# Kernel tuning notes

Measured on AMD Instinct MI355X. Metric: run time of the kernel, lower is better.

## Reference

```python
"""One inference step of a hybrid diffusion / flow-matching backbone (DEPTH layers, shared weights for two request groups).

Each layer: adaLN-modulated parameter-free LayerNorm -> parallel token mixers on the same input
(A: short gated conv mixer, B: bidirectional chunked GLA) from ONE combined input projection,
each branch projected to D_MODEL, merged with per-channel sigmoid gates, ONE output projection,
DeepNorm post-LN residual; then adaLN-modulated PEER product-key expert channel mixer, DeepNorm post-LN.
Context tokens (modulated by c_ctx) read only context; latent tokens (modulated by c) read latent plus
context through the GLA scan states (each latent scan starts from its direction's final context state).

Inputs:
  x_prompt  (BATCH, SEQ, D_MODEL)         context tokens of new requests
  x_sample  (DEC_BATCH, DEC_SEQ, D_MODEL) noisy latent tokens (grid width GRID_W)
  state_gla (DEC_BATCH, DEPTH, 2, GLA_HEADS, DK_HEAD, DV_HEAD) cached final context GLA states
            (axis 2: 0 = forward scan, 1 = backward scan) for PAST_LEN context tokens
  c         (DEC_BATCH, D_MODEL) conditioning vectors; c_ctx (D_MODEL,) context modulation vector
  then the layer weights (stacked over DEPTH).
Returns the tuple (y_prompt, y_sample, new_state_gla):
  y_prompt      (BATCH, SEQ, D_MODEL)
  y_sample      (DEC_BATCH, DEC_SEQ, D_MODEL)
  new_state_gla (BATCH, DEPTH, 2, GLA_HEADS, DK_HEAD, DV_HEAD)
"""
import jax, jax.numpy as jnp
from jax import lax
import numpy as np

D_MODEL = 2048
BATCH = 16
SEQ = 256
DEPTH = 2
DEC_BATCH = 8
DEC_SEQ = 4096

GRID_W = 64
D_CONV = D_MODEL // 2
CONV_W = 3
GLA_HEADS = 4
D_K = D_MODEL // 2
D_V = D_MODEL
DK_HEAD = D_K // GLA_HEADS
DV_HEAD = D_V // GLA_HEADS
GK_RANK = 16
GATE_NORM = 16.0
LOG_DECAY_MIN = -1.0
GLA_CHUNK = 64
N_KEYS = 128
N_EXPERTS = N_KEYS * N_KEYS
PEER_HEADS = 8
PEER_DK = 256
PEER_TOPK = 16
PEER_BLOCK = 128
N_ADA = 6
D_IN = 3 * D_CONV + 2 * D_K + 2 * D_V + 2 * GK_RANK + 2 * D_MODEL
ALPHA = (2.0 * DEPTH) ** 0.25
BETA = (8.0 * DEPTH) ** -0.25
LN_EPS = 1e-5


def layer_norm(x, gain=None, bias=None):
    xf = x.astype(jnp.float32)
    mu = jnp.mean(xf, axis=-1, keepdims=True)
    var = jnp.mean(jnp.square(xf - mu), axis=-1, keepdims=True)
    y = (xf - mu) * lax.rsqrt(var + LN_EPS)
    if gain is not None:
        y = y * gain.astype(jnp.float32) + bias.astype(jnp.float32)
    return y.astype(x.dtype)


def conv3(u, w, axis):
    n = u.shape[axis]
    pad = [(1, 1) if a == axis else (0, 0) for a in range(u.ndim)]
    up = jnp.pad(u, pad)
    return (lax.slice_in_dim(up, 0, n, axis=axis) * w[0]
            + lax.slice_in_dim(up, 1, n + 1, axis=axis) * w[1]
            + lax.slice_in_dim(up, 2, n + 2, axis=axis) * w[2])


def conv_latent(u, w):
    B, T, C = u.shape
    rows = T // GRID_W
    g = u.reshape(B, rows, GRID_W, C)
    half = C // 2
    gh = conv3(g[..., :half], w[:, :half], axis=2)
    gv = conv3(g[..., half:], w[:, half:], axis=1)
    return jnp.concatenate([gh, gv], axis=-1).reshape(B, T, C)


def to_heads(t):
    B, T, W = t.shape
    return t.reshape(B, T, GLA_HEADS, W // GLA_HEADS).transpose(0, 2, 1, 3)


def gla_chunked(q, k, v, g, s0):
    out_dtype = v.dtype
    B, H, T, dk = q.shape
    dv = v.shape[-1]
    n = T // GLA_CHUNK
    f32 = jnp.float32
    q = q.astype(f32).reshape(B, H, n, GLA_CHUNK, dk)
    k = k.astype(f32).reshape(B, H, n, GLA_CHUNK, dk)
    v = v.astype(f32).reshape(B, H, n, GLA_CHUNK, dv)
    b = jnp.cumsum(g.astype(f32).reshape(B, H, n, GLA_CHUNK, dk), axis=3)
    b_last = b[:, :, :, -1:, :]
    qe = q * jnp.exp(b)
    ke = k * jnp.exp(-b)
    kd = k * jnp.exp(b_last - b)
    tril = jnp.tril(jnp.ones((GLA_CHUNK, GLA_CHUNK), dtype=bool))
    att = jnp.where(tril, jnp.einsum('bhncd,bhnsd->bhncs', qe, ke), 0.0)
    o_intra = jnp.einsum('bhncs,bhnse->bhnce', att, v)
    decay = jnp.exp(b_last[:, :, :, 0, :])

    def step(S, xs):
        qe_c, kd_c, v_c, dl = xs
        o_c = jnp.einsum('bhcd,bhde->bhce', qe_c, S)
        S = S * dl[..., :, None] + jnp.einsum('bhcd,bhce->bhde', kd_c, v_c)
        return S, o_c

    xs = (jnp.moveaxis(qe, 2, 0), jnp.moveaxis(kd, 2, 0), jnp.moveaxis(v, 2, 0), jnp.moveaxis(decay, 2, 0))
    S, o_inter = lax.scan(step, s0.astype(f32), xs)
    o = (o_intra + jnp.moveaxis(o_inter, 0, 2)).reshape(B, H, T, dv)
    return o.astype(out_dtype), S


def parallel_mixer(h, latent, s_f0, s_b0, w_in, w_conv, w_a, w_gk_up, b_gk, w_gla_norm, w_b, w_o):
    B, T, _ = h.shape
    z = h @ w_in
    sizes = (D_CONV, D_CONV, D_CONV, D_K, D_K, D_V, D_V, GK_RANK, GK_RANK, D_MODEL, D_MODEL)
    cb, cc, cx, q, k, v, r, lf, lb, ga, gb = jnp.split(z, np.cumsum(sizes)[:-1].tolist(), axis=-1)
    u = cc * cx
    u = conv_latent(u, w_conv) if latent else conv3(u, w_conv, axis=1)
    y_a = (cb * u) @ w_a
    g_f = jnp.maximum(jax.nn.log_sigmoid((lf @ w_gk_up[0] + b_gk[0]).astype(jnp.float32)) / GATE_NORM, LOG_DECAY_MIN)
    g_b = jnp.maximum(jax.nn.log_sigmoid((lb @ w_gk_up[1] + b_gk[1]).astype(jnp.float32)) / GATE_NORM, LOG_DECAY_MIN)
    qh = to_heads(q * (DK_HEAD ** -0.5))
    kh = to_heads(k)
    vh = to_heads(v)
    o_f, s_f = gla_chunked(qh, kh, vh, to_heads(g_f), s_f0)
    flip = lambda t: jnp.flip(t, axis=2)
    o_b, s_b = gla_chunked(flip(qh), flip(kh), flip(vh), flip(to_heads(g_b)), s_b0)
    o = (o_f + flip(o_b)).astype(jnp.float32)
    o = o * lax.rsqrt(jnp.mean(jnp.square(o), axis=-1, keepdims=True) + LN_EPS)
    o = o * w_gla_norm.reshape(GLA_HEADS, 1, DV_HEAD).astype(jnp.float32)
    o = o.astype(h.dtype).transpose(0, 2, 1, 3).reshape(B, T, D_V) * jax.nn.silu(r)
    y_b = o @ w_b
    y = jax.nn.sigmoid(ga) * y_a + jax.nn.sigmoid(gb) * y_b
    return y @ w_o, s_f, s_b


def peer_ffn(h, w_pq, sub_keys, w_u, w_v):
    B, T, D = h.shape
    xb = h.reshape(-1, PEER_BLOCK, D)

    def block(x):
        qq = (x @ w_pq).reshape(PEER_BLOCK, PEER_HEADS, 2, PEER_DK // 2)
        s1 = jnp.einsum('phd,nd->phn', qq[:, :, 0], sub_keys[0])
        s2 = jnp.einsum('phd,nd->phn', qq[:, :, 1], sub_keys[1])
        v1, i1 = lax.top_k(s1, PEER_TOPK)
        v2, i2 = lax.top_k(s2, PEER_TOPK)
        cand = (v1[..., :, None] + v2[..., None, :]).reshape(PEER_BLOCK, PEER_HEADS, PEER_TOPK * PEER_TOPK)
        sv, si = lax.top_k(cand, PEER_TOPK)
        e1 = jnp.take_along_axis(i1, si // PEER_TOPK, axis=-1)
        e2 = jnp.take_along_axis(i2, si % PEER_TOPK, axis=-1)
        idx = e1 * N_KEYS + e2
        gate = jax.nn.softmax(sv.astype(jnp.float32), axis=-1).astype(x.dtype)
        act = jax.nn.gelu(jnp.einsum('pd,phkd->phk', x, w_u[idx]))
        return jnp.einsum('phk,phkd->pd', gate * act, w_v[idx])

    return lax.map(block, xb).reshape(B, T, D)


def trunk_layer(x, cond, latent, s_f0, s_b0, w_in, w_conv, w_a, w_gk_up, b_gk, w_gla_norm, w_b, w_o,
                w_ada, b_ada, ln_g, ln_b, w_pq, peer_keys, peer_u, peer_v):
    mod = jax.nn.silu(cond) @ w_ada + b_ada
    sh1, sc1, g1, sh2, sc2, g2 = jnp.split(mod[:, None, :], N_ADA, axis=-1)
    h = layer_norm(x) * (1.0 + sc1) + sh1
    m, s_f, s_b = parallel_mixer(h, latent, s_f0, s_b0, w_in, w_conv, w_a, w_gk_up, b_gk, w_gla_norm, w_b, w_o)
    x = layer_norm(ALPHA * x + g1 * m, ln_g[0], ln_b[0])
    h = layer_norm(x) * (1.0 + sc2) + sh2
    f = peer_ffn(h, w_pq, peer_keys, peer_u, peer_v)
    x = layer_norm(ALPHA * x + g2 * f, ln_g[1], ln_b[1])
    return x, s_f, s_b


def setup_inputs(seed: int = 0) -> dict:
    key = jax.random.key(seed)
    ks = jax.random.split(key, 24)
    f32 = jnp.float32

    def nrm(k, shape, s):
        return jax.random.normal(k, shape, f32) * s

    return {
        'x_prompt': nrm(ks[0], (BATCH, SEQ, D_MODEL), 1.0),
        'x_sample': nrm(ks[1], (DEC_BATCH, DEC_SEQ, D_MODEL), 1.0),
        'state_gla': nrm(ks[2], (DEC_BATCH, DEPTH, 2, GLA_HEADS, DK_HEAD, DV_HEAD), 0.5),
        'c': nrm(ks[3], (DEC_BATCH, D_MODEL), 1.0),
        'c_ctx': nrm(ks[4], (D_MODEL,), 1.0),
        'w_in': nrm(ks[5], (DEPTH, D_MODEL, D_IN), D_MODEL ** -0.5),
        'w_conv': nrm(ks[6], (DEPTH, CONV_W, D_CONV), CONV_W ** -0.5),
        'w_a': nrm(ks[7], (DEPTH, D_CONV, D_MODEL), D_CONV ** -0.5),
        'w_gk_up': nrm(ks[8], (DEPTH, 2, GK_RANK, D_K), GK_RANK ** -0.5),
        'b_gk': nrm(ks[9], (DEPTH, 2, D_K), 0.1),
        'w_gla_norm': 1.0 + nrm(ks[10], (DEPTH, D_V), 0.02),
        'w_b': nrm(ks[11], (DEPTH, D_V, D_MODEL), D_V ** -0.5),
        'w_o': nrm(ks[12], (DEPTH, D_MODEL, D_MODEL), BETA * D_MODEL ** -0.5),
        'w_ada': nrm(ks[13], (DEPTH, D_MODEL, N_ADA * D_MODEL), 0.5 * D_MODEL ** -0.5),
        'b_ada': nrm(ks[14], (DEPTH, N_ADA * D_MODEL), 0.02),
        'ln_g': 1.0 + nrm(ks[15], (DEPTH, 2, D_MODEL), 0.02),
        'ln_b': nrm(ks[16], (DEPTH, 2, D_MODEL), 0.02),
        'w_pq': nrm(ks[17], (DEPTH, D_MODEL, PEER_HEADS * PEER_DK), D_MODEL ** -0.5),
        'peer_keys': nrm(ks[18], (DEPTH, 2, N_KEYS, PEER_DK // 2), (PEER_DK // 2) ** -0.5),
        'peer_u': nrm(ks[19], (DEPTH, N_EXPERTS, D_MODEL), D_MODEL ** -0.5),
        'peer_v': nrm(ks[20], (DEPTH, N_EXPERTS, D_MODEL), BETA * 0.3),
    }


def reference(x_prompt, x_sample, state_gla, c, c_ctx, w_in, w_conv, w_a, w_gk_up, b_gk, w_gla_norm, w_b, w_o,
              w_ada, b_ada, ln_g, ln_b, w_pq, peer_keys, peer_u, peer_v):
    xp = x_prompt
    xs = x_sample
    zero_state = jnp.zeros((x_prompt.shape[0], GLA_HEADS, DK_HEAD, DV_HEAD), jnp.float32)
    cond_ctx = c_ctx[None, :]
    ctx_states = []
    for l in range(DEPTH):
        lw = (w_in[l], w_conv[l], w_a[l], w_gk_up[l], b_gk[l], w_gla_norm[l], w_b[l], w_o[l],
              w_ada[l], b_ada[l], ln_g[l], ln_b[l], w_pq[l], peer_keys[l], peer_u[l], peer_v[l])
        xp, s_f, s_b = trunk_layer(xp, cond_ctx, False, zero_state, zero_state, *lw)
        ctx_states.append(jnp.stack([s_f, s_b], axis=1))
        xs, _, _ = trunk_layer(xs, c, True, state_gla[:, l, 0], state_gla[:, l, 1], *lw)
    new_state_gla = jnp.stack(ctx_states, axis=1).astype(x_prompt.dtype)
    return (xp, xs, new_state_gla)
```

## Files before the change

kernel.hip:

```cpp
#include <hip/hip_runtime.h>
#include <cstdio>
#include <cstdint>

#ifndef STORE_POLICY
#define STORE_POLICY 1
#endif
#ifndef MK_ONE_LAUNCH
#define MK_ONE_LAUNCH 1
#endif

#define LAS __attribute__((address_space(3)))
typedef unsigned short bf16_t;
typedef short bf16x8 __attribute__((ext_vector_type(8)));
typedef float f32x4 __attribute__((ext_vector_type(4)));
typedef unsigned u32x4 __attribute__((ext_vector_type(4)));
typedef int i32x4 __attribute__((ext_vector_type(4)));
typedef unsigned u32x2 __attribute__((ext_vector_type(2)));
typedef __bf16 bf16x2_t __attribute__((ext_vector_type(2)));

constexpr int D = 2048, TCTX = 4096, TLAT = 32768, T = TCTX + TLAT;
constexpr int NINP = 13568;
constexpr int NADA = 12288;
constexpr float ALPHA = 1.41421356237f;
constexpr float LN_EPS = 1e-5f;
constexpr int LDS_TOTAL = 155648;
constexpr int MISC_OFF = LDS_TOTAL - 64;

constexpr size_t al256(size_t x) { return (x + 255) & ~(size_t)255; }
constexpr size_t WS_BAR = 0;
constexpr size_t WS_MOD = 16384;
constexpr size_t WS_WIN = WS_MOD + 1048576;
constexpr size_t WS_WA = WS_WIN + (size_t)2 * NINP * 2048 * 2;
constexpr size_t WS_WB = WS_WA + (size_t)2 * 2048 * 1024 * 2;
constexpr size_t WS_WO = WS_WB + (size_t)2 * 2048 * 2048 * 2;
constexpr size_t WS_WPQ = WS_WO + (size_t)2 * 2048 * 2048 * 2;
constexpr size_t WS_H = WS_WPQ + (size_t)2 * 2048 * 2048 * 2;
constexpr size_t WS_Z1 = WS_H + (size_t)T * 2048 * 2;
constexpr size_t WS_Z2 = WS_Z1 + (size_t)T * 3072 * 2;
constexpr size_t WS_Z3 = WS_Z2 + (size_t)T * 4096 * 2;
constexpr size_t WS_Z4 = WS_Z3 + (size_t)T * 2048 * 2;
constexpr size_t WS_U16 = WS_Z4;
constexpr size_t WS_V8 = WS_U16 + (size_t)16384 * 2048 * 2;
constexpr size_t WS_VS = WS_V8 + (size_t)16384 * 2048;
constexpr size_t WS_Z5 = WS_Z4 + (size_t)T * 4096 * 2;
constexpr size_t WS_END0 = WS_Z5 + (size_t)T * 32 * 4;
constexpr size_t WS_H8IN = al256(WS_END0);
constexpr size_t WS_W8IN = WS_H8IN + (size_t)T * 2048;
constexpr size_t WS_CSIN = WS_W8IN + (size_t)2 * NINP * 2048;
constexpr size_t WS_HSIN = WS_CSIN + (size_t)2 * NINP * 4;
constexpr size_t WS_END = WS_HSIN + (size_t)T * 4;

__device__ __forceinline__ unsigned cvt_pk_bf16(float lo, float hi) { unsigned r; asm("v_cvt_pk_bf16_f32 %0, %1, %2" : "=v"(r) : "v"(lo), "v"(hi)); return r; }
__device__ __forceinline__ bf16_t f2bf(float x) { return (bf16_t)(cvt_pk_bf16(x, 0.f) & 0xffffu); }
__device__ __forceinline__ float bf_lo(unsigned w) { return __uint_as_float(w << 16); }
__device__ __forceinline__ float bf_hi(unsigned w) { return __uint_as_float(w & 0xffff0000u); }
__device__ __forceinline__ float bf1(bf16_t u) { return __uint_as_float((unsigned)u << 16); }
__device__ __forceinline__ float wmax(float v) {
#pragma unroll
    for (int sh = 32; sh >= 1; sh >>= 1) v = fmaxf(v, __shfl_xor(v, sh));
    return v; }
__device__ __forceinline__ unsigned pack_i8(float a, float b, float c, float d) { const int q0 = __float2int_rn(a), q1 = __float2int_rn(b), q2 = __float2int_rn(c), q3 = __float2int_rn(d);
    return ((unsigned)q0 & 255u) | (((unsigned)q1 & 255u) << 8) | (((unsigned)q2 & 255u) << 16) | ((unsigned)q3 << 24); }
__device__ __forceinline__ float wsum(float v) {
#pragma unroll
    for (int m = 32; m >= 1; m >>= 1) v += __shfl_xor(v, m);
    return v;
}
__device__ __forceinline__ float sigmoidf_(float x) { return __builtin_amdgcn_rcpf(1.f + __expf(-x)); }
__device__ __forceinline__ float siluf_(float x) { return x * sigmoidf_(x); }
__device__ __forceinline__ float gelu_tanh(float x) {
    const float y = 0.7978845608028654f * (x + 0.044715f * x * x * x);
    const float e = __expf(2.f * y);
    const float th = 1.f - 2.f * __builtin_amdgcn_rcpf(e + 1.f);
    return 0.5f * x * (1.f + th);
}
__device__ __forceinline__ float dot2bf(unsigned a, unsigned b, float acc) { return __builtin_amdgcn_fdot2_f32_bf16(__builtin_bit_cast(bf16x2_t, a), __builtin_bit_cast(bf16x2_t, b), acc, false); }

#define XB_TMO      128
#define XB_XCNT(j)  (256  + 64 * (j))
#define XB_XSUB(j)  (1280 + 64 * (j))
#define XB_XGEN(j)  (2304 + 64 * (j))
#define XB_TOP      3328
#define XB_TOPGEN   3392
#define XCD_BAR_WORDS 3456
#define XB_SPIN_CAP (1u << 18)
__device__ __forceinline__ unsigned xb_ld(unsigned* p)              { return __hip_atomic_load(p, __ATOMIC_RELAXED, __HIP_MEMORY_SCOPE_AGENT); }
__device__ __forceinline__ unsigned xb_add(unsigned* p, unsigned v) { return __hip_atomic_fetch_add(p, v, __ATOMIC_RELAXED, __HIP_MEMORY_SCOPE_AGENT); }
__device__ __forceinline__ unsigned xb_xcc_id() { return (unsigned)__builtin_amdgcn_s_getreg((3 << 11) | 20) & 0xFu; }
#define XB_SPIN(cond, bar) do { unsigned _sp = 0; while (cond) { __builtin_amdgcn_s_sleep(1); \
    if ((++_sp & 255u) == 0u) { if (xb_ld(&(bar)[XB_TMO])) break; if (_sp > XB_SPIN_CAP) { atomicAdd(&(bar)[XB_TMO], 1u); break; } } } } while (0)
struct XcdBarrier { unsigned* bar; unsigned x; volatile LAS unsigned* st; };
__device__ __forceinline__ XcdBarrier xcd_barrier_post(unsigned* bar, volatile LAS unsigned* st) {
    XcdBarrier b; b.bar = bar; b.x = xb_xcc_id(); b.st = st;
    if (threadIdx.x == 0) (void)xb_add(&bar[XB_XCNT(b.x)], 1u);
    return b;
}
__device__ __forceinline__ void xcd_barrier_complete(unsigned* bar, unsigned x, unsigned& nloc, unsigned& nx) {
    const unsigned G = gridDim.x * gridDim.y * gridDim.z;
    unsigned sum, cnt, mine, sp = 0u;
    for (;;) {
        sum = 0u; cnt = 0u; mine = 0u;
#pragma unroll
        for (unsigned j = 0; j < 16; ++j) { const unsigned c = xb_ld(&bar[XB_XCNT(j)]); sum += c; cnt += (c > 0u) ? 1u : 0u; mine = (j == x) ? c : mine; }
// ... 285 lines not shown
    }
    __syncthreads();
    red[kq * 64 + nn] = m;
    __syncthreads();
    if (F.tid < 64) { float mm = 0.f;
#pragma unroll
        for (int q = 0; q < 8; ++q) mm = fmaxf(mm, red[q * 64 + F.tid]);
        const float scl = mm > 0.f ? mm * (1.f / 127.f) : 1.f; scales[n0 + F.tid] = scl; red[512 + F.tid] = 1.f / scl; }
    __syncthreads();
    const float inv = red[512 + nn];
    for (int k0 = 0; k0 < K; k0 += 256) {
        float vals[32];
#pragma unroll
        for (int i = 0; i < 32; ++i) vals[i] = sc >= 0 ? src[(size_t)(k0 + i * 8 + kq) * ldsrc + sc] : 0.f;
#pragma unroll
        for (int i = 0; i < 32; ++i) tile[nn * 272 + i * 8 + kq] = (unsigned char)(__float2int_rn(vals[i] * inv) & 255);
        __syncthreads();
#pragma unroll
        for (int i = 0; i < 2; ++i) { const int id = F.tid + 512 * i, r = id >> 4, kc = id & 15; const u32x4 o = *(const LAS u32x4*)(tile + r * 272 + kc * 16);
            *(u32x4*)(dst + (size_t)(n0 + r) * K + k0 + kc * 16) = o; }
        __syncthreads();
    }
}
struct MapId { __device__ __forceinline__ int operator()(int n) const { return n; } };
struct MapInOff { int off; __device__ __forceinline__ int operator()(int n) const { n += off; return n < 9216 ? n : (n < 13312 ? n + 32 : (n < 13344 ? n - 13312 + 9216 : -1)); } };
struct MapIn { __device__ __forceinline__ int operator()(int n) const { return n < 9216 ? n : (n < 13312 ? n + 32 : (n < 13344 ? n - 13312 + 9216 : -1)); } };
__device__ __forceinline__ void conv_tables(const Frame0& F0, int l) {
    PHASE_IDS(F0);
    for (int e = F.bid * 8 + F.wave; e < 16384; e += F.nb * 8) {
        const float* s = F.peer_v + ((size_t)l * 16384 + e) * 2048;
        float4 v[8]; float m = 0.f;
#pragma unroll
        for (int i = 0; i < 8; ++i) { v[i] = *(const float4*)(s + i * 256 + F.lane * 4); m = fmaxf(m, fmaxf(fmaxf(fabsf(v[i].x), fabsf(v[i].y)), fmaxf(fabsf(v[i].z), fabsf(v[i].w)))); }
#pragma unroll
        for (int sh = 32; sh >= 1; sh >>= 1) m = fmaxf(m, __shfl_xor(m, sh));
        const float sc = m > 0.f ? m * (1.f / 127.f) : 1.f, inv = 1.f / sc;
#pragma unroll
        for (int i = 0; i < 8; ++i) *(unsigned*)(F.V8 + (size_t)e * 2048 + i * 256 + F.lane * 4) = pack_i8(v[i].x * inv, v[i].y * inv, v[i].z * inv, v[i].w * inv);
        if (F.lane == 0) F.VS[e] = sc;
    }
    for (int e = F.bid * 8 + F.wave; e < 16384; e += F.nb * 8) {
        const float* s = F.peer_u + ((size_t)l * 16384 + e) * 2048;
        float m = 0.f;
#pragma unroll
        for (int i = 0; i < 8; ++i) { const float4 v = *(const float4*)(s + i * 256 + F.lane * 4); m = fmaxf(m, fmaxf(fmaxf(fabsf(v.x), fabsf(v.y)), fmaxf(fabsf(v.z), fabsf(v.w)))); }
        m = wmax(m);
        if (F.lane == 0) F.VS[16384 + e] = m > 0.f ? m * (1.f / 127.f) : 1.f;
    }
}
__device__ __forceinline__ void phase_prologue(const Frame0& F0) {
    phase_mod(F0);
    {
        PHASE_IDS(F0);
        for (int sidx = F.bid; sidx < 2 * 276; sidx += F.nb) {
            const int l = sidx / 276, r = sidx % 276;
            if (r < 212) tr_strip8(F, F.w_in + (size_t)l * 2048 * 13344, 13344, F.ws + WS_W8IN + (size_t)l * NINP * 2048, (float*)(F.ws + WS_CSIN) + (size_t)l * NINP, 2048, r * 64, MapIn());
            else if (r < 244) tr_strip8(F, F.w_b + (size_t)l * 2048 * 2048, 2048, (unsigned char*)F.WB + (size_t)l * 2048 * 2048, (float*)((unsigned char*)F.WB + (size_t)2 * 2048 * 2048) + l * 2048, 2048, (r - 212) * 64, MapId());
            else tr_strip8(F, F.w_pq + (size_t)l * 2048 * 2048, 2048, (unsigned char*)F.WPQ + (size_t)l * 2048 * 2048, (float*)((unsigned char*)F.WPQ + (size_t)2 * 2048 * 2048) + l * 2048, 2048, (r - 244) * 64, MapId());
        }
    }
    for (int l = 0; l < 2; ++l) {
        Frame P; fill_frame(P, F0);
        tr_convert(F0, P.w_in + (size_t)l * 2048 * 13344, 13344, P.WIN + ((size_t)l * NINP + 4096) * 2048, 2048, 3072, MapInOff{4096});
        tr_convert(F0, P.w_in + (size_t)l * 2048 * 13344, 13344, P.WIN + ((size_t)l * NINP + 13312) * 2048, 2048, 256, MapInOff{13312});
        tr_convert(F0, P.w_a + (size_t)l * 1024 * 2048, 2048, P.WA + (size_t)l * 2048 * 1024, 1024, 2048, MapId());
        tr_convert(F0, P.w_o + (size_t)l * 2048 * 2048, 2048, P.WO + (size_t)l * 2048 * 2048, 2048, 2048, MapId());
    }
}

__device__ __forceinline__ void phase_lnmod(const Frame0& F0, int l) {
    PHASE_IDS(F0);
    const int stride = F.nb * 8;
    int row = F.bid * 8 + F.wave;
    float4 v[8], shv[8], scv[8]; int cci = -1;
    if (row < T) { const float* xr = xrow_in(F, l, row);
#pragma unroll
        for (int i = 0; i < 8; ++i) v[i] = *(const float4*)(xr + i * 256 + F.lane * 4); }
    for (; row < T; row += stride) {
        float4 vn[8];
        const int nrow = row + stride;
        if (nrow < T) { const float* xn = xrow_in(F, l, nrow);
#pragma unroll
            for (int i = 0; i < 8; ++i) vn[i] = *(const float4*)(xn + i * 256 + F.lane * 4); }
        else {
#pragma unroll
            for (int i = 0; i < 8; ++i) vn[i] = v[i]; }
        const int ci = cond_of(row);
        if (ci != cci) { const float* md = F.MOD + (size_t)(l * 9 + ci) * NADA; cci = ci;
#pragma unroll
            for (int i = 0; i < 8; ++i) { shv[i] = *(const float4*)(md + i * 256 + F.lane * 4); scv[i] = *(const float4*)(md + 2048 + i * 256 + F.lane * 4); } }
        float s = 0.f;
#pragma unroll
        for (int i = 0; i < 8; ++i) s += (v[i].x + v[i].y) + (v[i].z + v[i].w);
        const float mean = wsum(s) * (1.f / 2048.f);
        float q = 0.f;
#pragma unroll
        for (int i = 0; i < 8; ++i) { const float a = v[i].x - mean, b = v[i].y - mean, c = v[i].z - mean, d = v[i].w - mean; q += (a * a + b * b) + (c * c + d * d); }
        const float rstd = rsqrtf(wsum(q) * (1.f / 2048.f) + LN_EPS);
        float am = 0.f;
#pragma unroll
        for (int i = 0; i < 8; ++i) { const int col = i * 256 + F.lane * 4;
            const float4 sh = shv[i], sc = scv[i];
            const float y0 = (v[i].x - mean) * rstd * (1.f + sc.x) + sh.x, y1 = (v[i].y - mean) * rstd * (1.f + sc.y) + sh.y;
            const float y2 = (v[i].z - mean) * rstd * (1.f + sc.z) + sh.z, y3 = (v[i].w - mean) * rstd * (1.f + sc.w) + sh.w;
            if (row < TCTX) { u32x2 o; o.x = cvt_pk_bf16(y0, y1); o.y = cvt_pk_bf16(y2, y3); *(u32x2*)(F.H + (size_t)row * D + col) = o; }
            v[i].x = y0; v[i].y = y1; v[i].z = y2; v[i].w = y3; am = fmaxf(am, fmaxf(fmaxf(fabsf(y0), fabsf(y1)), fmaxf(fabsf(y2), fabsf(y3)))); }
        am = wmax(am);
        const float hs = am > 0.f ? am * (1.f / 127.f) : 1.f, hinv = 1.f / hs;
#pragma unroll
        for (int i = 0; i < 8; ++i) *(unsigned*)(F.ws + WS_H8IN + (size_t)row * D + i * 256 + F.lane * 4) = pack_i8(v[i].x * hinv, v[i].y * hinv, v[i].z * hinv, v[i].w * hinv);
        if (F.lane == 0) ((float*)(F.ws + WS_HSIN))[row] = hs;
#pragma unroll
        for (int i = 0; i < 8; ++i) v[i] = vn[i];
    }
}

__device__ __forceinline__ unsigned dpp_ror8(unsigned x) { return (unsigned)__builtin_amdgcn_update_dpp(0, (int)x, 0x128, 0xf, 0xf, true); }
__device__ __forceinline__ void store_rows128(bf16_t* base, size_t ld, int fr, int fq, const u32x4 w0, const u32x4 w1) {
// ... 74 lines not shown
        const int rw = u.pm * 256 + wr * 64;
        const int colt = u.pn * 256;
        f32x4 cs[2][2];
#pragma unroll
        for (int bj = 0; bj < 2; ++bj)
#pragma unroll
            for (int n = 0; n < 2; ++n) cs[bj][n] = *(const f32x4*)(CS + colt + wc * 64 + bj * 32 + 8 * fq + 4 * n);
        if (u.pn < 52) {
            bf16_t* base; int ld, c;
            if (u.pn < 12) { base = Z1; ld = 3072; c = colt; }
            else if (u.pn < 16) { base = ZQ; ld = 1024; c = colt - 3072; }
            else if (u.pn < 20) { base = ZK; ld = 1024; c = colt - 4096; }
            else if (u.pn < 28) { base = ZV; ld = 2048; c = colt - 5120; }
            else if (u.pn < 36) { base = Z3; ld = 2048; c = colt - 7168; }
            else if (u.pn < 44) { base = GA; ld = 2048; c = colt - 9216; }
            else { base = GB; ld = 2048; c = colt - 11264; }
#pragma unroll
            for (int ai = 0; ai < 2; ++ai)
#pragma unroll
                for (int m = 0; m < 4; ++m) { const float rs = RS[rw + ai * 128 + m * 16 + fr]; f32x4 v[2][2];
#pragma unroll
                    for (int bj = 0; bj < 2; ++bj)
#pragma unroll
                        for (int n = 0; n < 2; ++n)
#pragma unroll
                            for (int j = 0; j < 4; ++j) v[bj][n][j] = (float)acc[ai][bj][m][n][j] * rs * cs[bj][n][j];
                    store_rows128(base + (size_t)(rw + ai * 128 + m * 16) * ld + c + wc * 64, (size_t)ld, fr, fq, pack8(v[0][0], v[0][1]), pack8(v[1][0], v[1][1])); }
        } else if (wc == 0) {
#pragma unroll
            for (int ai = 0; ai < 2; ++ai)
#pragma unroll
                for (int m = 0; m < 4; ++m) { const float rs = RS[rw + ai * 128 + m * 16 + fr]; float* rowp = Z5 + (size_t)(rw + fr + ai * 128 + m * 16) * 32 + 8 * fq; f32x4 v0, v1;
#pragma unroll
                    for (int j = 0; j < 4; ++j) { v0[j] = (float)acc[ai][0][m][0][j] * rs * cs[0][0][j]; v1[j] = (float)acc[ai][0][m][1][j] * rs * cs[0][1][j]; }
                    *(f32x4*)(rowp) = v0; *(f32x4*)(rowp + 4) = v1; }
        }
    }
};
struct EpiA {
    static constexpr bool PERM = true;
    const bf16_t* Z4; bf16_t* Y;
    __device__ __forceinline__ void operator()(const f32x4 (&acc)[2][2][4][2], const pg8::Unit& u, int wr, int wc, int fr0, int fq0) const {
        int fr = fr0, fq = fq0; asm volatile("" : "+v"(fr), "+v"(fq));
        const int rw = u.pm * 256 + wr * 64, cw = u.pn * 256 + wc * 64;
#pragma unroll
        for (int ai = 0; ai < 2; ++ai)
#pragma unroll
            for (int m = 0; m < 4; ++m) { const size_t row = (size_t)(rw + fr + ai * 128 + m * 16);
                u32x4 w[2];
#pragma unroll
                for (int bj = 0; bj < 2; ++bj) { const int col = cw + bj * 32 + 8 * fq;
                    const u32x4 g = *(const u32x4*)(Z4 + row * 2048 + col);
                    const f32x4 v0 = acc[ai][bj][m][0], v1 = acc[ai][bj][m][1];
                    w[bj].x = cvt_pk_bf16(sigmoidf_(bf_lo(g.x)) * v0[0], sigmoidf_(bf_hi(g.x)) * v0[1]);
                    w[bj].y = cvt_pk_bf16(sigmoidf_(bf_lo(g.y)) * v0[2], sigmoidf_(bf_hi(g.y)) * v0[3]);
                    w[bj].z = cvt_pk_bf16(sigmoidf_(bf_lo(g.z)) * v1[0], sigmoidf_(bf_hi(g.z)) * v1[1]);
                    w[bj].w = cvt_pk_bf16(sigmoidf_(bf_lo(g.w)) * v1[2], sigmoidf_(bf_hi(g.w)) * v1[3]); }
                store_rows128(Y + (size_t)(rw + ai * 128 + m * 16) * 2048 + cw, 2048, fr, fq, w[0], w[1]); }
    }
};
struct EpiB {
    static constexpr bool PERM = true;
    const bf16_t* Z4; bf16_t* Y;
    __device__ __forceinline__ void operator()(const f32x4 (&acc)[2][2][4][2], const pg8::Unit& u, int wr, int wc, int fr0, int fq0) const {
        int fr = fr0, fq = fq0; asm volatile("" : "+v"(fr), "+v"(fq));
        const int rw = u.pm * 256 + wr * 64, cw = u.pn * 256 + wc * 64;
#pragma unroll
        for (int ai = 0; ai < 2; ++ai)
#pragma unroll
            for (int m = 0; m < 4; ++m) { const size_t row = (size_t)(rw + fr + ai * 128 + m * 16);
                u32x4 w[2];
#pragma unroll
                for (int bj = 0; bj < 2; ++bj) { const int col = cw + bj * 32 + 8 * fq;
                    const u32x4 g = *(const u32x4*)(Z4 + row * 2048 + col);
                    const u32x4 y = *(const u32x4*)(Y + row * 2048 + col);
                    const f32x4 v0 = acc[ai][bj][m][0], v1 = acc[ai][bj][m][1];
                    w[bj].x = cvt_pk_bf16(bf_lo(y.x) + sigmoidf_(bf_lo(g.x)) * v0[0], bf_hi(y.x) + sigmoidf_(bf_hi(g.x)) * v0[1]);
                    w[bj].y = cvt_pk_bf16(bf_lo(y.y) + sigmoidf_(bf_lo(g.y)) * v0[2], bf_hi(y.y) + sigmoidf_(bf_hi(g.y)) * v0[3]);
                    w[bj].z = cvt_pk_bf16(bf_lo(y.z) + sigmoidf_(bf_lo(g.z)) * v1[0], bf_hi(y.z) + sigmoidf_(bf_hi(g.z)) * v1[1]);
                    w[bj].w = cvt_pk_bf16(bf_lo(y.w) + sigmoidf_(bf_lo(g.w)) * v1[2], bf_hi(y.w) + sigmoidf_(bf_hi(g.w)) * v1[3]); }
                store_rows128(Y + (size_t)(rw + ai * 128 + m * 16) * 2048 + cw, 2048, fr, fq, w[0], w[1]); }
    }
};
struct EpiO {
    static constexpr bool PERM = true;
    const float *xp, *xs, *xo; const float* MODl; bf16_t* T1; int l;
    __device__ __forceinline__ void operator()(const f32x4 (&acc)[2][2][4][2], const pg8::Unit& u, int wr, int wc, int fr0, int fq0) const {
        int fr = fr0, fq = fq0; asm volatile("" : "+v"(fr), "+v"(fq));
        const int cw = u.pn * 256 + wc * 64;
        const int rbase = u.pm * 256;
        const float* g1 = MODl + (size_t)cond_of(rbase) * NADA + 2 * 2048;
        const float* xb = (l == 0) ? (rbase < TCTX ? xp + (size_t)rbase * D : xs + (size_t)(rbase - TCTX) * D) : xo + (size_t)rbase * D;
#pragma unroll
        for (int ai = 0; ai < 2; ++ai)
#pragma unroll
            for (int m = 0; m < 4; ++m) { const int rl0 = wr * 64 + ai * 128 + m * 16, rl = rl0 + fr; u32x4 w[2];
#pragma unroll
                for (int bj = 0; bj < 2; ++bj) { f32x4 r[2]; const int col = cw + bj * 32 + 8 * fq;
#pragma unroll
                    for (int n = 0; n < 2; ++n) {
                        const f32x4 xv = *(const f32x4*)(xb + (size_t)rl * D + col + 4 * n);
                        const f32x4 gvv = *(const f32x4*)(g1 + col + 4 * n);
                        r[n] = xv * ALPHA + gvv * acc[ai][bj][m][n]; }
                    w[bj] = pack8(r[0], r[1]); }
                store_rows128(T1 + (size_t)(rbase + rl0) * D + cw, (size_t)D, fr, fq, w[0], w[1]);
                __builtin_amdgcn_sched_barrier(0); }
// ... 46 lines not shown
#pragma unroll
        for (int bj = 0; bj < 2; ++bj)
#pragma unroll
            for (int n = 0; n < 2; ++n) cs[bj][n] = *(const f32x4*)(CS + cw + bj * 32 + 8 * fq + 4 * n);
#pragma unroll
        for (int ai = 0; ai < 2; ++ai)
#pragma unroll
            for (int m = 0; m < 4; ++m) { const size_t row = (size_t)(rw + fr + ai * 128 + m * 16); const float rs = RS[row];
                u32x4 w[2];
#pragma unroll
                for (int bj = 0; bj < 2; ++bj) { const int col = cw + bj * 32 + 8 * fq;
                    const u32x4 g = *(const u32x4*)(Z4 + row * 2048 + col);
                    const u32x4 y = *(const u32x4*)(Y + row * 2048 + col);
                    f32x4 v0, v1;
#pragma unroll
                    for (int j = 0; j < 4; ++j) { v0[j] = (float)acc[ai][bj][m][0][j] * rs * cs[bj][0][j]; v1[j] = (float)acc[ai][bj][m][1][j] * rs * cs[bj][1][j]; }
                    w[bj].x = cvt_pk_bf16(bf_lo(y.x) + sigmoidf_(bf_lo(g.x)) * v0[0], bf_hi(y.x) + sigmoidf_(bf_hi(g.x)) * v0[1]);
                    w[bj].y = cvt_pk_bf16(bf_lo(y.y) + sigmoidf_(bf_lo(g.y)) * v0[2], bf_hi(y.y) + sigmoidf_(bf_hi(g.y)) * v0[3]);
                    w[bj].z = cvt_pk_bf16(bf_lo(y.z) + sigmoidf_(bf_lo(g.z)) * v1[0], bf_hi(y.z) + sigmoidf_(bf_hi(g.z)) * v1[1]);
                    w[bj].w = cvt_pk_bf16(bf_lo(y.w) + sigmoidf_(bf_lo(g.w)) * v1[2], bf_hi(y.w) + sigmoidf_(bf_hi(g.w)) * v1[3]); }
                store_rows128(Y + (size_t)(rw + ai * 128 + m * 16) * 2048 + cw, 2048, fr, fq, w[0], w[1]); }
    }
};
template <class Epi, bool I8 = false>
__device__ __forceinline__ void run_gemm(const Frame& F, const bf16_t* A, const bf16_t* Bt, int N, int K, const Epi& E) {
    pg8::Gemm g{A, Bt, T, N, K}; pg8::StaticOrder S; S.init(T, N, F.nb, F.bid);
    pg8::gemm_phase<Epi, pg8::StaticOrder, true, true, I8>(F.lds, g, S, E);
}
#define B_ZQ(F) ((F).Z2)
#define B_ZK(F) ((F).Z2 + (size_t)T * 1024)
#define B_ZV(F) ((F).Z2 + (size_t)T * 2048)
#define B_GA(F) ((F).Z4)
#define B_GB(F) ((F).Z4 + (size_t)T * 2048)
#define B_Y(F)  ((F).Z1 + (size_t)T * 1024)
#define B_QDF(F) ((F).H)
#define B_KDF(F) ((F).H + (size_t)T * 1024)
#define B_QDB(F) ((F).H + (size_t)T * 2048)
#define B_KDB(F) ((F).Z4)
#define B_DEC(F) ((float*)((F).Z4 + (size_t)T * 1024))
#define B_OF(F) ((F).Z2)
#define B_BIN(F) ((F).H)
#define B_QQ(F) ((F).Z2 + (size_t)T * 2048)
#define B_T1(F) ((F).Z4 + (size_t)T * 2048)
__device__ __forceinline__ void phase_gemm_in(const Frame0& F0, int l) {
    {
        PHASE_IDS(F0); EpiIn E{F.Z1, B_ZQ(F), B_ZK(F), B_ZV(F), F.Z3, B_GA(F), B_GB(F), F.Z5};
        pg8::Gemm g{F.H, F.WIN + (size_t)l * NINP * 2048, T, NINP, 2048}; SubsetOrder S{0, F.nb, F.bid};
        pg8::gemm_phase<EpiIn, SubsetOrder, true, true, false>(F.lds, g, S, E); }
    {
        PHASE_IDS(F0); EpiInS E{F.Z1, B_ZQ(F), B_ZK(F), B_ZV(F), F.Z3, B_GA(F), B_GB(F), F.Z5, (const float*)(F.ws + WS_HSIN), (const float*)(F.ws + WS_CSIN) + (size_t)l * NINP};
        pg8::Gemm g{(const bf16_t*)(F.ws + WS_H8IN), (const bf16_t*)(F.ws + WS_W8IN + (size_t)l * NINP * 2048), T, NINP, 2048}; SubsetOrder S{1, F.nb, F.bid};
        pg8::gemm_phase<EpiInS, SubsetOrder, true, true, true>(F.lds, g, S, E); }
}
__device__ __forceinline__ void phase_gemm_a(const Frame0& F0, int l) { PHASE_IDS(F0); EpiA E{B_GA(F), B_Y(F)}; run_gemm(F, F.H, F.WA + (size_t)l * 2048 * 1024, 2048, 1024, E); }
__device__ __forceinline__ void phase_gemm_b(const Frame0& F0, int l) { PHASE_IDS(F0);
    EpiBS E{B_GB(F), B_Y(F), F.VS + 110592, (const float*)((const unsigned char*)F.WB + (size_t)2 * 2048 * 2048) + l * 2048};
    run_gemm<EpiBS, true>(F, B_BIN(F), (const bf16_t*)((const unsigned char*)F.WB + (size_t)l * 2048 * 2048), 2048, 2048, E); }
__device__ __forceinline__ void phase_gemm_o(const Frame0& F0, int l) { PHASE_IDS(F0); EpiO E{F.x_prompt, F.x_sample, F.out, F.MOD + (size_t)l * 9 * NADA, B_T1(F), l}; run_gemm(F, B_Y(F), F.WO + (size_t)l * 2048 * 2048, 2048, 2048, E); }
__device__ __forceinline__ void phase_gemm_pq(const Frame0& F0, int l) { PHASE_IDS(F0);
    EpiPlainS E{B_QQ(F), 2048, F.VS + 32768, (const float*)((const unsigned char*)F.WPQ + (size_t)2 * 2048 * 2048) + l * 2048};
    run_gemm<EpiPlainS, true>(F, (const bf16_t*)((const unsigned char*)F.Z3 + ((size_t)64 << 20)), (const bf16_t*)((const unsigned char*)F.WPQ + (size_t)l * 2048 * 2048), 2048, 2048, E); }

__device__ __forceinline__ void phase_conv(const Frame0& F0, int l) {
    PHASE_IDS(F0);
    const bf16_t* Z1 = F.Z1; bf16_t* AIN = F.H;
    const size_t gth = (size_t)F.nb * 512;
    for (size_t it = (size_t)F.bid * 512 + F.tid; it < (size_t)T * 128; it += gth) {
        const int t = (int)(it >> 7), ch = (int)(it & 127) * 8;
        int dlt; bool vm, vp;
        if (t < TCTX) { const int pos = t & 255; dlt = 1; vm = pos > 0; vp = pos < 255; }
        else { const int tau = (t - TCTX) & 4095;
            if (ch < 512) { dlt = 1; vm = (tau & 63) > 0; vp = (tau & 63) < 63; } else { dlt = 64; vm = tau >= 64; vp = tau < 4032; } }
        const bf16_t* zr = Z1 + (size_t)t * 3072;
        const u32x4 zero = {0u, 0u, 0u, 0u};
        const u32x4 cb = *(const u32x4*)(zr + ch), cc0 = *(const u32x4*)(zr + 1024 + ch), cx0 = *(const u32x4*)(zr + 2048 + ch);
        const u32x4 ccm = vm ? *(const u32x4*)(zr - (size_t)dlt * 3072 + 1024 + ch) : zero, cxm = vm ? *(const u32x4*)(zr - (size_t)dlt * 3072 + 2048 + ch) : zero;
        const u32x4 ccp = vp ? *(const u32x4*)(zr + (size_t)dlt * 3072 + 1024 + ch) : zero, cxp = vp ? *(const u32x4*)(zr + (size_t)dlt * 3072 + 2048 + ch) : zero;
        const float* wc = F.w_conv + (size_t)l * 3072 + ch;
        const float4 w0a = *(const float4*)(wc), w0b = *(const float4*)(wc + 4), w1a = *(const float4*)(wc + 1024), w1b = *(const float4*)(wc + 1028), w2a = *(const float4*)(wc + 2048), w2b = *(const float4*)(wc + 2052);
        const float w0[8] = {w0a.x, w0a.y, w0a.z, w0a.w, w0b.x, w0b.y, w0b.z, w0b.w};
        const float w1[8] = {w1a.x, w1a.y, w1a.z, w1a.w, w1b.x, w1b.y, w1b.z, w1b.w};
        const float w2[8] = {w2a.x, w2a.y, w2a.z, w2a.w, w2b.x, w2b.y, w2b.z, w2b.w};
        float o[8];
#pragma unroll
        for (int j = 0; j < 4; ++j) {
            const float um0 = bf_lo(ccm[j]) * bf_lo(cxm[j]), um1 = bf_hi(ccm[j]) * bf_hi(cxm[j]);
            const float u00 = bf_lo(cc0[j]) * bf_lo(cx0[j]), u01 = bf_hi(cc0[j]) * bf_hi(cx0[j]);
            const float up0 = bf_lo(ccp[j]) * bf_lo(cxp[j]), up1 = bf_hi(ccp[j]) * bf_hi(cxp[j]);
            o[2 * j] = bf_lo(cb[j]) * (um0 * w0[2 * j] + u00 * w1[2 * j] + up0 * w2[2 * j]);
            o[2 * j + 1] = bf_hi(cb[j]) * (um1 * w0[2 * j + 1] + u01 * w1[2 * j + 1] + up1 * w2[2 * j + 1]);
        }
        u32x4 w; w.x = cvt_pk_bf16(o[0], o[1]); w.y = cvt_pk_bf16(o[2], o[3]); w.z = cvt_pk_bf16(o[4], o[5]); w.w = cvt_pk_bf16(o[6], o[7]);
        *(u32x4*)(AIN + (size_t)t * 1024 + ch) = w;
    }
}

__device__ __forceinline__ float logsig_(float x) { return fminf(x, 0.f) - __logf(1.f + __expf(-fabsf(x))); }
__device__ __forceinline__ void phase_gla_prep(const Frame0& F0, int l) {
    PHASE_IDS(F0);
    LAS float* LF = (LAS float*)F.lds;
    LAS float* HT = LF + 2048;
    const int tid = F.tid;
    const int d = tid & 255, half = tid >> 8, p0 = half * 32;
    const bf16_t* ZQ = B_ZQ(F); const bf16_t* ZK = B_ZK(F); const float* Z5 = F.Z5;
    for (int u = F.bid; u < (T / 64) * 4; u += F.nb) {
        const int ch = u >> 2, head = u & 3, tb = ch * 64;
        __syncthreads();
        { const int row = tid >> 3, part = tid & 7; const f32x4 v = *(const f32x4*)(Z5 + (size_t)(tb + row) * 32 + part * 4);
          *(LAS f32x4*)(LF + (part >> 2) * 1024 + row * 16 + (part & 3) * 4) = v; }
        bf16_t qv[32], kv[32];
#pragma unroll
        for (int i = 0; i < 32; ++i) { const size_t ro = (size_t)(tb + p0 + i) * 1024 + head * 256 + d; qv[i] = ZQ[ro]; kv[i] = ZK[ro]; }
        __syncthreads();
#pragma unroll 1
        for (int dir = 0; dir < 2; ++dir) {
            float wg[16];
#pragma unroll
            for (int r = 0; r < 16; ++r) wg[r] = F.w_gk[((size_t)(l * 2 + dir) * 16 + r) * 1024 + head * 256 + d];
            const float gbias = F.b_gk[(size_t)(l * 2 + dir) * 1024 + head * 256 + d];
            float b[32];
#pragma unroll
            for (int i = 0; i < 32; ++i) { float x = gbias; const LAS float* lf = LF + dir * 1024 + (p0 + i) * 16;
#pragma unroll
                for (int r = 0; r < 16; ++r) x += lf[r] * wg[r];
                b[i] = fmaxf(logsig_(x) * 0.0625f, -1.0f); }
            float tot;
            if (!dir) {
#pragma unroll
                for (int i = 1; i < 32; ++i) b[i] += b[i - 1];
                tot = b[31];
            } else {
#pragma unroll
                for (int i = 30; i >= 0; --i) b[i] += b[i + 1];
                tot = b[0];
            }
            HT[half * 256 + d] = tot;
            __syncthreads();
            const float other = HT[(1 - half) * 256 + d];
            const float blast = tot + other;
            const float addv = (dir == 0) ? (half ? other : 0.f) : (half ? 0.f : other);
            bf16_t* QD = dir ? B_QDB(F) : B_QDF(F); bf16_t* KD = dir ? B_KDB(F) : B_KDF(F);
#pragma unroll
            for (int i = 0; i < 32; ++i) {
                const float bb = b[i] + addv; const size_t ro = (size_t)(tb + p0 + i) * 1024 + head * 256 + d;
                QD[ro] = f2bf(bf1(qv[i]) * 0.0625f * __expf(bb - blast));
                KD[ro] = f2bf(bf1(kv[i]) * __expf(blast - bb));
// ... 735 lines not shown
```

Baseline: 9.608 ms.

## Quantize conv-branch activations and w_a weights to int8 for the A-projection GEMM

The conv mixer phase now computes a per-token absmax across the 1024 channels, using a wave reduction plus an LDS exchange among the two-wave pairs that share a token. It writes int8 activations and a per-row scale instead of bf16. The w_a weights are quantized to int8 per-column in the prologue strip pass rather than converted to bf16. The A-branch GEMM runs as an int8 GEMM with a dequantizing epilogue that applies row and column scales before the sigmoid gate. This halves operand bytes and uses the int8 matrix path, at the cost of quantization error and an extra block barrier per conv iteration.

```diff
diff --git a/kernel.hip b/kernel.hip
--- a/kernel.hip
+++ b/kernel.hip
@@ -48,7 +48,8 @@
 constexpr size_t WS_W8IN = WS_H8IN + (size_t)T * 2048;
 constexpr size_t WS_CSIN = WS_W8IN + (size_t)2 * NINP * 2048;
 constexpr size_t WS_HSIN = WS_CSIN + (size_t)2 * NINP * 4;
-constexpr size_t WS_END = WS_HSIN + (size_t)T * 4;
+constexpr size_t WS_ASIN = WS_HSIN + (size_t)T * 4;
+constexpr size_t WS_END = WS_ASIN + (size_t)T * 4;
 
 __device__ __forceinline__ unsigned cvt_pk_bf16(float lo, float hi) { unsigned r; asm("v_cvt_pk_bf16_f32 %0, %1, %2" : "=v"(r) : "v"(lo), "v"(hi)); return r; }
 __device__ __forceinline__ bf16_t f2bf(float x) { return (bf16_t)(cvt_pk_bf16(x, 0.f) & 0xffffu); }
@@ -440,18 +441,18 @@
     phase_mod(F0);
     {
         PHASE_IDS(F0);
-        for (int sidx = F.bid; sidx < 2 * 276; sidx += F.nb) {
-            const int l = sidx / 276, r = sidx % 276;
+        for (int sidx = F.bid; sidx < 2 * 308; sidx += F.nb) {
+            const int l = sidx / 308, r = sidx % 308;
             if (r < 212) tr_strip8(F, F.w_in + (size_t)l * 2048 * 13344, 13344, F.ws + WS_W8IN + (size_t)l * NINP * 2048, (float*)(F.ws + WS_CSIN) + (size_t)l * NINP, 2048, r * 64, MapIn());
             else if (r < 244) tr_strip8(F, F.w_b + (size_t)l * 2048 * 2048, 2048, (unsigned char*)F.WB + (size_t)l * 2048 * 2048, (float*)((unsigned char*)F.WB + (size_t)2 * 2048 * 2048) + l * 2048, 2048, (r - 212) * 64, MapId());
-            else tr_strip8(F, F.w_pq + (size_t)l * 2048 * 2048, 2048, (unsigned char*)F.WPQ + (size_t)l * 2048 * 2048, (float*)((unsigned char*)F.WPQ + (size_t)2 * 2048 * 2048) + l * 2048, 2048, (r - 244) * 64, MapId());
+            else if (r < 276) tr_strip8(F, F.w_pq + (size_t)l * 2048 * 2048, 2048, (unsigned char*)F.WPQ + (size_t)l * 2048 * 2048, (float*)((unsigned char*)F.WPQ + (size_t)2 * 2048 * 2048) + l * 2048, 2048, (r - 244) * 64, MapId());
+            else tr_strip8(F, F.w_a + (size_t)l * 1024 * 2048, 2048, (unsigned char*)F.WA + (size_t)l * 2048 * 1024, (float*)((unsigned char*)F.WA + (size_t)2 * 2048 * 1024) + l * 2048, 1024, (r - 276) * 64, MapId());
         }
     }
     for (int l = 0; l < 2; ++l) {
         Frame P; fill_frame(P, F0);
         tr_convert(F0, P.w_in + (size_t)l * 2048 * 13344, 13344, P.WIN + ((size_t)l * NINP + 4096) * 2048, 2048, 3072, MapInOff{4096});
         tr_convert(F0, P.w_in + (size_t)l * 2048 * 13344, 13344, P.WIN + ((size_t)l * NINP + 13312) * 2048, 2048, 256, MapInOff{13312});
-        tr_convert(F0, P.w_a + (size_t)l * 1024 * 2048, 2048, P.WA + (size_t)l * 2048 * 1024, 1024, 2048, MapId());
         tr_convert(F0, P.w_o + (size_t)l * 2048 * 2048, 2048, P.WO + (size_t)l * 2048 * 2048, 2048, 2048, MapId());
     }
 }
@@ -632,6 +633,30 @@
                 for (int bj = 0; bj < 2; ++bj) { const int col = cw + bj * 32 + 8 * fq;
                     const u32x4 g = *(const u32x4*)(Z4 + row * 2048 + col);
                     const f32x4 v0 = acc[ai][bj][m][0], v1 = acc[ai][bj][m][1];
+                    w[bj].x = cvt_pk_bf16(sigmoidf_(bf_lo(g.x)) * v0[0], sigmoidf_(bf_hi(g.x)) * v0[1]);
+                    w[bj].y = cvt_pk_bf16(sigmoidf_(bf_lo(g.y)) * v0[2], sigmoidf_(bf_hi(g.y)) * v0[3]);
+                    w[bj].z = cvt_pk_bf16(sigmoidf_(bf_lo(g.z)) * v1[0], sigmoidf_(bf_hi(g.z)) * v1[1]);
+                    w[bj].w = cvt_pk_bf16(sigmoidf_(bf_lo(g.w)) * v1[2], sigmoidf_(bf_hi(g.w)) * v1[3]); }
+                store_rows128(Y + (size_t)(rw + ai * 128 + m * 16) * 2048 + cw, 2048, fr, fq, w[0], w[1]); }
+    }
+};
+struct EpiAS {
+    static constexpr bool PERM = true;
+    const bf16_t* Z4; bf16_t* Y; const float* RS; const float* CS;
+    __device__ __forceinline__ void operator()(const i32x4 (&acc)[2][2][4][2], const pg8::Unit& u, int wr, int wc, int fr0, int fq0) const {
+        int fr = fr0, fq = fq0; asm volatile("" : "+v"(fr), "+v"(fq));
+        const int rw = u.pm * 256 + wr * 64, cw = u.pn * 256 + wc * 64;
+#pragma unroll
+        for (int ai = 0; ai < 2; ++ai)
+#pragma unroll
+            for (int m = 0; m < 4; ++m) { const size_t row = (size_t)(rw + fr + ai * 128 + m * 16); const float rs = RS[row];
+                u32x4 w[2];
+#pragma unroll
+                for (int bj = 0; bj < 2; ++bj) { const int col = cw + bj * 32 + 8 * fq;
+                    const u32x4 g = *(const u32x4*)(Z4 + row * 2048 + col);
+                    const f32x4 c0 = *(const f32x4*)(CS + col), c1 = *(const f32x4*)(CS + col + 4); f32x4 v0, v1;
+#pragma unroll
+                    for (int jj = 0; jj < 4; ++jj) { v0[jj] = (float)acc[ai][bj][m][0][jj] * rs * c0[jj]; v1[jj] = (float)acc[ai][bj][m][1][jj] * rs * c1[jj]; }
                     w[bj].x = cvt_pk_bf16(sigmoidf_(bf_lo(g.x)) * v0[0], sigmoidf_(bf_hi(g.x)) * v0[1]);
                     w[bj].y = cvt_pk_bf16(sigmoidf_(bf_lo(g.y)) * v0[2], sigmoidf_(bf_hi(g.y)) * v0[3]);
                     w[bj].z = cvt_pk_bf16(sigmoidf_(bf_lo(g.z)) * v1[0], sigmoidf_(bf_hi(g.z)) * v1[1]);
@@ -784,7 +809,9 @@
         pg8::Gemm g{(const bf16_t*)(F.ws + WS_H8IN), (const bf16_t*)(F.ws + WS_W8IN + (size_t)l * NINP * 2048), T, NINP, 2048}; SubsetOrder S{1, F.nb, F.bid};
         pg8::gemm_phase<EpiInS, SubsetOrder, true, true, true>(F.lds, g, S, E); }
 }
-__device__ __forceinline__ void phase_gemm_a(const Frame0& F0, int l) { PHASE_IDS(F0); EpiA E{B_GA(F), B_Y(F)}; run_gemm(F, F.H, F.WA + (size_t)l * 2048 * 1024, 2048, 1024, E); }
+__device__ __forceinline__ void phase_gemm_a(const Frame0& F0, int l) { PHASE_IDS(F0);
+    EpiAS E{B_GA(F), B_Y(F), (const float*)(F.ws + WS_ASIN), (const float*)((const unsigned char*)F.WA + (size_t)2 * 2048 * 1024) + l * 2048};
+    run_gemm<EpiAS, true>(F, F.H, (const bf16_t*)((const unsigned char*)F.WA + (size_t)l * 2048 * 1024), 2048, 1024, E); }
 __device__ __forceinline__ void phase_gemm_b(const Frame0& F0, int l) { PHASE_IDS(F0);
     EpiBS E{B_GB(F), B_Y(F), F.VS + 110592, (const float*)((const unsigned char*)F.WB + (size_t)2 * 2048 * 2048) + l * 2048};
     run_gemm<EpiBS, true>(F, B_BIN(F), (const bf16_t*)((const unsigned char*)F.WB + (size_t)l * 2048 * 2048), 2048, 2048, E); }
@@ -795,9 +822,12 @@
 
 __device__ __forceinline__ void phase_conv(const Frame0& F0, int l) {
     PHASE_IDS(F0);
-    const bf16_t* Z1 = F.Z1; bf16_t* AIN = F.H;
+    const bf16_t* Z1 = F.Z1; unsigned char* AIN = (unsigned char*)F.H;
+    float* AS = (float*)(F.ws + WS_ASIN);
+    LAS float* red = (LAS float*)F.lds;
     const size_t gth = (size_t)F.nb * 512;
-    for (size_t it = (size_t)F.bid * 512 + F.tid; it < (size_t)T * 128; it += gth) {
+    int par = 0;
+    for (size_t it = (size_t)F.bid * 512 + F.tid; it < (size_t)T * 128; it += gth, par ^= 8) {
         const int t = (int)(it >> 7), ch = (int)(it & 127) * 8;
         int dlt; bool vm, vp;
         if (t < TCTX) { const int pos = t & 255; dlt = 1; vm = pos > 0; vp = pos < 255; }
@@ -813,7 +843,7 @@
         const float w0[8] = {w0a.x, w0a.y, w0a.z, w0a.w, w0b.x, w0b.y, w0b.z, w0b.w};
         const float w1[8] = {w1a.x, w1a.y, w1a.z, w1a.w, w1b.x, w1b.y, w1b.z, w1b.w};
         const float w2[8] = {w2a.x, w2a.y, w2a.z, w2a.w, w2b.x, w2b.y, w2b.z, w2b.w};
-        float o[8];
+        float o[8]; float am = 0.f;
 #pragma unroll
         for (int j = 0; j < 4; ++j) {
             const float um0 = bf_lo(ccm[j]) * bf_lo(cxm[j]), um1 = bf_hi(ccm[j]) * bf_hi(cxm[j]);
@@ -821,9 +851,16 @@
             const float up0 = bf_lo(ccp[j]) * bf_lo(cxp[j]), up1 = bf_hi(ccp[j]) * bf_hi(cxp[j]);
             o[2 * j] = bf_lo(cb[j]) * (um0 * w0[2 * j] + u00 * w1[2 * j] + up0 * w2[2 * j]);
             o[2 * j + 1] = bf_hi(cb[j]) * (um1 * w0[2 * j + 1] + u01 * w1[2 * j + 1] + up1 * w2[2 * j + 1]);
-        }
-        u32x4 w; w.x = cvt_pk_bf16(o[0], o[1]); w.y = cvt_pk_bf16(o[2], o[3]); w.z = cvt_pk_bf16(o[4], o[5]); w.w = cvt_pk_bf16(o[6], o[7]);
-        *(u32x4*)(AIN + (size_t)t * 1024 + ch) = w;
+            am = fmaxf(am, fmaxf(fabsf(o[2 * j]), fabsf(o[2 * j + 1])));
+        }
+        am = wmax(am);
+        if (F.lane == 0) red[par + F.wave] = am;
+        __syncthreads();
+        am = fmaxf(red[par + (F.wave & 6)], red[par + (F.wave & 6) + 1]);
+        const float as = am > 0.f ? am * (1.f / 127.f) : 1.f, ainv = 1.f / as;
+        u32x2 w; w.x = pack_i8(o[0] * ainv, o[1] * ainv, o[2] * ainv, o[3] * ainv); w.y = pack_i8(o[4] * ainv, o[5] * ainv, o[6] * ainv, o[7] * ainv);
+        *(u32x2*)(AIN + (size_t)t * 1024 + ch) = w;
+        if ((F.tid & 127) == 0) AS[t] = as;
     }
 }
 
```

New measurement: 9.504 ms. About the same (-1.1%).
